# Kernel optimization log

Hardware: AMD Instinct MI355X
Metric: run time of the kernel (lower is better)

## Reference

```python
"""Hybrid bidirectional encoder trunk (2 layers), applied with shared weights to two request batches.

Each layer (post-norm, DeepNorm):  x <- LayerNorm(ALPHA * x + W_out( g_a * A(x) + g_r * R(x) ))
  one combined input projection of x gives: q/k/v for 3 dilated head groups, attention SiLU gate,
  recurrent-branch input, recurrent SiLU gate, and the two per-channel merge-gate logits.
  A: LongNet-style dilated sliding-window attention, head groups (window, dilation) = (128,1),(512,4),(2048,16),
     keys gathered by stride (residue classes), +-window/2 tokens each side, T5 relative bias (shared table),
     groups combined per head slot with weights proportional to their softmax denominators; SiLU gated; projected to D_MODEL.
  R: centred width-4 depthwise conv, then forward and backward RG-LRU scans (separate gates / Lambda), summed; SiLU gated;
     projected to D_MODEL.
Inputs : x_prompt (BATCH, SEQ, D_MODEL), x_sample (DEC_BATCH, DEC_SEQ, D_MODEL), weights.
Outputs: (y_prompt (BATCH, SEQ, D_MODEL), y_sample (DEC_BATCH, DEC_SEQ, D_MODEL)).
"""
import jax, jax.numpy as jnp
from jax import lax
import numpy as np

D_MODEL = 2048
BATCH = 1
SEQ = 8192
DEPTH = 2
DEC_BATCH = 2
DEC_SEQ = 16384

HEAD_DIM = 128
HEADS_PER_GROUP = 4
DILATED_GROUPS = ((128, 1), (512, 4), (2048, 16))
N_GROUPS = len(DILATED_GROUPS)
N_ATTN_HEADS = N_GROUPS * HEADS_PER_GROUP
D_ATTN = N_ATTN_HEADS * HEAD_DIM
D_ATTN_OUT = HEADS_PER_GROUP * HEAD_DIM
Q_BLOCK = 64
NEG_INF = -1e30
D_RNN = D_MODEL
N_RNN_BLOCKS = 16
RNN_BLOCK = D_RNN // N_RNN_BLOCKS
CONV_WIDTH = 4
CONV_LEFT = 2
LRU_C = 8.0
REL_BUCKETS = 32
REL_MAX_DIST = 1024
ALPHA = (2.0 * DEPTH) ** 0.25
BETA = (8.0 * DEPTH) ** -0.25
LN_EPS = 1e-5
SPLITS = (D_ATTN, 2 * D_ATTN, 3 * D_ATTN, 3 * D_ATTN + D_ATTN_OUT,
          3 * D_ATTN + D_ATTN_OUT + D_RNN, 3 * D_ATTN + D_ATTN_OUT + 2 * D_RNN)
N_IN = 3 * D_ATTN + D_ATTN_OUT + 2 * D_RNN + 2 * D_MODEL


def t5_bucket(rel):
    """T5 bidirectional relative-position bucket for integer offsets rel = key - query (numpy, static)."""
    nb = REL_BUCKETS // 2
    max_exact = nb // 2
    ret = (rel > 0).astype(np.int32) * nb
    n = np.abs(rel)
    large = max_exact + (np.log(np.maximum(n, max_exact) / max_exact)
                         / np.log(REL_MAX_DIST / max_exact) * (nb - max_exact)).astype(np.int32)
    large = np.minimum(large, nb - 1)
    return (ret + np.where(n < max_exact, n, large)).astype(np.int32)


def layer_norm(x, g, b):
    xf = x.astype(jnp.float32)
    mu = jnp.mean(xf, -1, keepdims=True)
    var = jnp.mean(jnp.square(xf - mu), -1, keepdims=True)
    return ((xf - mu) * lax.rsqrt(var + LN_EPS) * g + b).astype(x.dtype)


def banded_attention(q, k, v, bias_tab, half):
    """Sliding-window attention, |i-j| <= half, on sequences q,k,v: (N, L, H, E).
    bias_tab: (2*half+1, H) bias per offset. Returns o (N, L, H, E) f32 and lse (N, L, H) f32."""
    N, L, H, E = q.shape
    nb = -(-L // Q_BLOCK)
    Lp = nb * Q_BLOCK
    W = Q_BLOCK + 2 * half
    qb = jnp.pad(q, ((0, 0), (0, Lp - L), (0, 0), (0, 0))).reshape(N, nb, Q_BLOCK, H, E)
    pad_kv = ((0, 0), (half, Lp - L + half), (0, 0), (0, 0))
    idx = np.arange(nb)[:, None] * Q_BLOCK + np.arange(W)[None, :]
    kb = jnp.pad(k, pad_kv)[:, idx]
    vb = jnp.pad(v, pad_kv)[:, idx].astype(jnp.float32)
    off = np.arange(W)[None, :] - half - np.arange(Q_BLOCK)[:, None]
    kpos = idx - half
    valid = (np.abs(off) <= half)[None] & ((kpos >= 0) & (kpos < L))[:, None, :]
    bias = jnp.transpose(bias_tab[np.clip(off, -half, half) + half], (2, 0, 1)).astype(jnp.float32)
    s = jnp.einsum('nbqhe,nbkhe->nbhqk', qb, kb, preferred_element_type=jnp.float32) * (E ** -0.5)
    s = jnp.where(valid[None, :, None], s + bias[None, None], NEG_INF)
    m = jnp.max(s, -1, keepdims=True)
    p = jnp.exp(s - m)
    den = jnp.sum(p, -1, keepdims=True)
    o = jnp.einsum('nbhqk,nbkhe->nbqhe', p, vb) / jnp.transpose(den, (0, 1, 3, 2, 4))
    lse = jnp.transpose((m + jnp.log(den))[..., 0], (0, 1, 3, 2))
    return o.reshape(N, Lp, H, E)[:, :L], lse.reshape(N, Lp, H)[:, :L]


def dilated_attention(q, k, v, rel_bias):
    """q,k,v: (B, S, N_ATTN_HEADS, E). Returns (B, S, HEADS_PER_GROUP, E)."""
    B, S, _, E = q.shape
    outs, lses = [], []
    for g, (window, dil) in enumerate(DILATED_GROUPS):
        half = window // (2 * dil)
        L = S // dil
        hs = slice(g * HEADS_PER_GROUP, (g + 1) * HEADS_PER_GROUP)
        tab = rel_bias[t5_bucket(np.arange(-half, half + 1) * dil)][:, hs]

        def split(t):
            return t[:, :, hs].reshape(B, L, dil, HEADS_PER_GROUP, E).transpose(0, 2, 1, 3, 4) \
                .reshape(B * dil, L, HEADS_PER_GROUP, E)

        o, lse = banded_attention(split(q), split(k), split(v), tab, half)
        outs.append(o.reshape(B, dil, L, HEADS_PER_GROUP, E).transpose(0, 2, 1, 3, 4)
                    .reshape(B, S, HEADS_PER_GROUP, E))
        lses.append(lse.reshape(B, dil, L, HEADS_PER_GROUP).transpose(0, 2, 1, 3)
                    .reshape(B, S, HEADS_PER_GROUP))
    wts = jax.nn.softmax(jnp.stack(lses), axis=0)
    return jnp.sum(wts[..., None] * jnp.stack(outs), axis=0)


def _lin_combine(c1, c2):
    a1, b1 = c1
    a2, b2 = c2
    return a1 * a2, a2 * b1 + b2


def rglru(xc, w_gate, b_gate, lam, reverse):
    """RG-LRU over positions. xc: (B, S, D_RNN) f32; w_gate (2, NB, RB, RB); b_gate (2, NB, RB); lam (D_RNN,)."""
    B, S, _ = xc.shape
    xb = xc.reshape(B, S, N_RNN_BLOCKS, RNN_BLOCK)
    gates = jax.nn.sigmoid(jnp.einsum('bsnc,gncd->gbsnd', xb, w_gate.astype(jnp.float32))
                           + b_gate.astype(jnp.float32)[:, None, None])
    r = gates[0].reshape(B, S, D_RNN)
    i = gates[1].reshape(B, S, D_RNN)
    log_a = -LRU_C * r * jax.nn.softplus(-lam.astype(jnp.float32))
    a = jnp.exp(log_a)
    b = jnp.sqrt(-jnp.expm1(2.0 * log_a)) * (i * xc)
    _, h = lax.associative_scan(_lin_combine, (a, b), axis=1, reverse=reverse)
    return h


def encoder_layer(x, w_in, b_in, conv_w, conv_b, lru_w, lru_b, lru_lam,
                  w_attn_o, w_rnn_o, w_out, ln_g, ln_b, rel_bias):
    B, S, _ = x.shape
    z = x @ w_in + b_in
    q, k, v, ga, xr, gr, gm = jnp.split(z, SPLITS, axis=-1)
    hshape = (B, S, N_ATTN_HEADS, HEAD_DIM)
    oa = dilated_attention(q.reshape(hshape), k.reshape(hshape), v.reshape(hshape), rel_bias)
    ya = (oa.reshape(B, S, D_ATTN_OUT).astype(x.dtype) * jax.nn.silu(ga)) @ w_attn_o
    xp = jnp.pad(xr, ((0, 0), (CONV_LEFT, CONV_WIDTH - 1 - CONV_LEFT), (0, 0)))
    xc = conv_b + sum(xp[:, j:j + S] * conv_w[j] for j in range(CONV_WIDTH))
    xc = xc.astype(jnp.float32)
    h = rglru(xc, lru_w[0], lru_b[0], lru_lam[0], False) + rglru(xc, lru_w[1], lru_b[1], lru_lam[1], True)
    yr = (h.astype(x.dtype) * jax.nn.silu(gr)) @ w_rnn_o
    g = jax.nn.sigmoid(gm).reshape(B, S, 2, D_MODEL)
    out = (g[:, :, 0] * ya + g[:, :, 1] * yr) @ w_out
    return layer_norm(ALPHA * x + out, ln_g, ln_b)


def setup_inputs(seed: int = 0) -> dict:
    key = jax.random.key(seed)
    ks = jax.random.split(key, 16)
    f32 = jnp.float32
    x_prompt = jax.random.normal(ks[0], (BATCH, SEQ, D_MODEL), f32)
    x_sample = jax.random.normal(ks[1], (DEC_BATCH, DEC_SEQ, D_MODEL), f32)
    w_in = jax.random.normal(ks[2], (DEPTH, D_MODEL, N_IN), f32) * D_MODEL ** -0.5
    w_in = w_in.at[:, :, 2 * D_ATTN:3 * D_ATTN].multiply(BETA)
    b_in = 0.01 * jax.random.normal(ks[3], (DEPTH, N_IN), f32)
    conv_w = jax.random.normal(ks[4], (DEPTH, CONV_WIDTH, D_RNN), f32) * CONV_WIDTH ** -0.5
    conv_b = 0.01 * jax.random.normal(ks[5], (DEPTH, D_RNN), f32)
    lru_w = jax.random.normal(ks[6], (DEPTH, 2, 2, N_RNN_BLOCKS, RNN_BLOCK, RNN_BLOCK), f32) * RNN_BLOCK ** -0.5
    lru_b = 0.01 * jax.random.normal(ks[7], (DEPTH, 2, 2, N_RNN_BLOCKS, RNN_BLOCK), f32)
    a_c = jax.random.uniform(ks[8], (DEPTH, 2, D_RNN), f32, minval=0.9, maxval=0.999)
    s = a_c ** (1.0 / LRU_C)
    lru_lam = jnp.log(s) - jnp.log1p(-s)
    w_attn_o = jax.random.normal(ks[9], (DEPTH, D_ATTN_OUT, D_MODEL), f32) * (D_ATTN_OUT ** -0.5) * BETA
    w_rnn_o = jax.random.normal(ks[10], (DEPTH, D_RNN, D_MODEL), f32) * (D_RNN ** -0.5) * BETA
    w_out = jax.random.normal(ks[11], (DEPTH, D_MODEL, D_MODEL), f32) * (D_MODEL ** -0.5) * BETA
    ln_g = 1.0 + 0.02 * jax.random.normal(ks[12], (DEPTH, D_MODEL), f32)
    ln_b = 0.02 * jax.random.normal(ks[13], (DEPTH, D_MODEL), f32)
    rel_bias = 0.1 * jax.random.normal(ks[14], (REL_BUCKETS, N_ATTN_HEADS), f32)
    return {"x_prompt": x_prompt, "x_sample": x_sample, "w_in": w_in, "b_in": b_in,
            "conv_w": conv_w, "conv_b": conv_b, "lru_w": lru_w, "lru_b": lru_b, "lru_lam": lru_lam,
            "w_attn_o": w_attn_o, "w_rnn_o": w_rnn_o, "w_out": w_out,
            "ln_g": ln_g, "ln_b": ln_b, "rel_bias": rel_bias}


def trunk(x, w_in, b_in, conv_w, conv_b, lru_w, lru_b, lru_lam, w_attn_o, w_rnn_o, w_out, ln_g, ln_b, rel_bias):
    for l in range(DEPTH):
        x = encoder_layer(x, w_in[l], b_in[l], conv_w[l], conv_b[l], lru_w[l], lru_b[l], lru_lam[l],
                          w_attn_o[l], w_rnn_o[l], w_out[l], ln_g[l], ln_b[l], rel_bias)
    return x


def reference(x_prompt, x_sample, w_in, b_in, conv_w, conv_b, lru_w, lru_b, lru_lam,
              w_attn_o, w_rnn_o, w_out, ln_g, ln_b, rel_bias):
    y_prompt = trunk(x_prompt, w_in, b_in, conv_w, conv_b, lru_w, lru_b, lru_lam,
                     w_attn_o, w_rnn_o, w_out, ln_g, ln_b, rel_bias)
    y_sample = trunk(x_sample, w_in, b_in, conv_w, conv_b, lru_w, lru_b, lru_lam,
                     w_attn_o, w_rnn_o, w_out, ln_g, ln_b, rel_bias)
    return (y_prompt, y_sample)
```

## Files before the change

### kernel.hip

```cpp
#include <hip/hip_runtime.h>
#include <hip/hip_cooperative_groups.h>
#include <cstdio>
#include <cstdint>
namespace cg = cooperative_groups;

#define LAS __attribute__((address_space(3)))
typedef unsigned short bf16_t;
typedef short bf16x8 __attribute__((ext_vector_type(8)));
typedef short s16x4 __attribute__((ext_vector_type(4)));
typedef float f32x4 __attribute__((ext_vector_type(4)));
typedef float f32x2 __attribute__((ext_vector_type(2)));
typedef unsigned u32x4 __attribute__((ext_vector_type(4)));
typedef unsigned u32x2 __attribute__((ext_vector_type(2)));

constexpr int DM = 2048, NIN = 13312, NTOK = 40960;
constexpr int C_Q = 0, C_K = 1536, C_V = 3072, C_GA = 4608, C_XR = 5120, C_GR = 7168, C_GM = 9216;
constexpr int C_TA = 1536;
constexpr int C_M = C_XR;
constexpr float ALPHA = 1.4142135623730951f, LN_EPS = 1e-5f;
constexpr float LOG2E = 1.4426950408889634f, LN2 = 0.6931471805599453f;

constexpr size_t MiB = 1u << 20;
constexpr size_t WS_BIAS = 1 * MiB, WS_WIN = 2 * MiB, WS_WA = 106 * MiB, WS_WR = 110 * MiB, WS_WO = 126 * MiB, WS_LW = 142 * MiB,
                 WS_XB = 146 * MiB, WS_Z = 306 * MiB, WS_LSE = 722 * MiB, WS_AGG = 723 * MiB, WS_CARRY = 731 * MiB, WS_END = 735 * MiB;
constexpr int LDS_BYTES = 147456;

__device__ const unsigned char T5B[3][129] = {
{11,11,11,11,11,11,11,11,11,11,11,11,11,11,11,10,10,10,10,10,10,10,10,10,10,10,10,10,10,10,10,10,10,10,10,10,10,10,9,9,9,9,9,9,9,9,9,9,9,9,8,8,8,8,8,8,8,7,6,5,4,3,2,1,0,17,18,19,20,21,22,23,24,24,24,24,24,24,24,25,25,25,25,25,25,25,25,25,25,25,25,26,26,26,26,26,26,26,26,26,26,26,26,26,26,26,26,26,26,26,26,26,26,26,27,27,27,27,27,27,27,27,27,27,27,27,27,27,27},
{13,13,13,13,13,13,13,13,13,13,13,13,13,13,13,13,13,13,13,13,13,13,13,12,12,12,12,12,12,12,12,12,12,12,12,12,12,12,12,12,12,12,11,11,11,11,11,11,11,11,11,11,10,10,10,10,10,10,9,9,9,8,8,4,0,20,24,24,25,25,25,26,26,26,26,26,26,27,27,27,27,27,27,27,27,27,27,28,28,28,28,28,28,28,28,28,28,28,28,28,28,28,28,28,28,28,29,29,29,29,29,29,29,29,29,29,29,29,29,29,29,29,29,29,29,29,29,29,29},
{15,15,15,15,15,15,15,15,15,15,15,15,15,15,15,15,15,15,15,15,15,15,15,15,15,15,15,15,15,15,14,14,14,14,14,14,14,14,14,14,14,14,14,14,14,13,13,13,13,13,13,13,13,13,12,12,12,12,12,11,11,10,10,9,0,25,26,26,27,27,28,28,28,28,28,29,29,29,29,29,29,29,29,29,30,30,30,30,30,30,30,30,30,30,30,30,30,30,30,31,31,31,31,31,31,31,31,31,31,31,31,31,31,31,31,31,31,31,31,31,31,31,31,31,31,31,31,31,31}};

__device__ __forceinline__ unsigned cvt_pk_bf16(float lo, float hi) { unsigned r; asm volatile("v_cvt_pk_bf16_f32 %0, %1, %2" : "=v"(r) : "v"(lo), "v"(hi)); return r; }
__device__ __forceinline__ float bf_lo(unsigned u) { return __uint_as_float(u << 16); }
__device__ __forceinline__ float bf_hi(unsigned u) { return __uint_as_float(u & 0xffff0000u); }
__device__ __forceinline__ float bf1(bf16_t u) { return __uint_as_float(((unsigned)u) << 16); }
__device__ __forceinline__ float sigm(float x) { return __builtin_amdgcn_rcpf(1.0f + __expf(-x)); }
__device__ __forceinline__ float silu(float x) { return x * sigm(x); }

namespace pg8 {
constexpr int BM = 256, BK = 64, HALF = 128, HTB = HALF * BK * 2, STAGE_BYTES = 8 * HTB, NXCD = 8, WGM = 8;
__host__ __device__ __forceinline__ int lds_byte(int r, int c) { const int st = (r >> 4) * 2 + (c >> 5), rr = r & 15, cc = c & 31, ob = rr * 64 + cc * 2; return st * 1024 + (ob ^ (((ob >> 9) & 1) << 5)); }
__host__ __device__ __forceinline__ void stage_rc(int b, int& R, int& C) { const int st = b / 1024, sb = b % 1024, swz = sb ^ (((sb >> 9) & 1) << 5); R = (st >> 1) * 16 + swz / 64; C = (st & 1) * 32 + (swz % 64) / 2; }
__host__ __device__ __forceinline__ int perm32(int rho) { const int n = rho >> 4, i = rho & 15; return 8 * (i >> 2) + 4 * n + (i & 3); }

struct Unit { int pm, pn; };
struct Gemm { const bf16_t* A; const bf16_t* Bt; int M, N, K, lda; };

struct StaticOrder {
    int nM, nN, nwg, G, c;
    __host__ __device__ void init(int M, int N, int G_, int c_) { nM = M / BM; nN = N / BM; nwg = nM * nN; G = G_; c = c_; }
    __host__ __device__ bool next(int i, Unit& u) const {
        const long L = (long)i * G + c; if (L >= nwg) return false;
        int wgid = (int)L; { const int q = nwg / NXCD, r = nwg % NXCD, xcd = wgid % NXCD, off = wgid / NXCD; wgid = (xcd < r ? xcd * (q + 1) : r * (q + 1) + (xcd - r) * q) + off; }
        const int nig = WGM * nN, gid = wgid / nig, fm = gid * WGM, gsz = (nM - fm) < WGM ? (nM - fm) : WGM;
        u.pm = fm + ((wgid % nig) % gsz); u.pn = (wgid % nig) / gsz; return true;
    }
};

struct EpiIn {
    bf16_t* O; int ldc; const float* bias;
    __device__ __forceinline__ void operator()(const f32x4 (&acc)[2][2][4][2], const Unit& u, int wr, int wc, int fr, int fq) const {
        const int row0 = u.pm * BM + wr * 64 + fr; const int col0 = u.pn * BM + wc * 32 + 8 * fq;
        f32x4 bv[2][2];
#pragma unroll
        for (int bj = 0; bj < 2; ++bj)
#pragma unroll
            for (int n = 0; n < 2; ++n) bv[bj][n] = *(const f32x4*)(bias + col0 + bj * HALF + 4 * n);
#pragma unroll
        for (int ai = 0; ai < 2; ++ai)
#pragma unroll
            for (int m = 0; m < 4; ++m) { bf16_t* rowp = O + (size_t)(row0 + ai * HALF + m * 16) * ldc + col0;
#pragma unroll
                for (int bj = 0; bj < 2; ++bj) { const f32x4 v0 = acc[ai][bj][m][0] + bv[bj][0], v1 = acc[ai][bj][m][1] + bv[bj][1];
                    u32x4 w; w.x = cvt_pk_bf16(v0[0], v0[1]); w.y = cvt_pk_bf16(v0[2], v0[3]); w.z = cvt_pk_bf16(v1[0], v1[1]); w.w = cvt_pk_bf16(v1[2], v1[3]);
                    *(u32x4*)(rowp + bj * HALF) = w; } }
    }
};
struct EpiGateA {
    bf16_t* Z;
    __device__ __forceinline__ void operator()(const f32x4 (&acc)[2][2][4][2], const Unit& u, int wr, int wc, int fr, int fq) const {
        const int row0 = u.pm * BM + wr * 64 + fr; const int col0 = u.pn * BM + wc * 32 + 8 * fq;
#pragma unroll
        for (int ai = 0; ai < 2; ++ai)
#pragma unroll
            for (int m = 0; m < 4; ++m) { bf16_t* zr = Z + (size_t)(row0 + ai * HALF + m * 16) * NIN + col0;
#pragma unroll
                for (int bj = 0; bj < 2; ++bj) { const f32x4 v0 = acc[ai][bj][m][0], v1 = acc[ai][bj][m][1];
                    const u32x4 g = *(const u32x4*)(zr + C_GM + bj * HALF);
                    u32x4 w; w.x = cvt_pk_bf16(v0[0] * sigm(bf_lo(g.x)), v0[1] * sigm(bf_hi(g.x))); w.y = cvt_pk_bf16(v0[2] * sigm(bf_lo(g.y)), v0[3] * sigm(bf_hi(g.y)));
                    w.z = cvt_pk_bf16(v1[0] * sigm(bf_lo(g.z)), v1[1] * sigm(bf_hi(g.z))); w.w = cvt_pk_bf16(v1[2] * sigm(bf_lo(g.w)), v1[3] * sigm(bf_hi(g.w)));
                    *(u32x4*)(zr + C_TA + bj * HALF) = w; } }
    }
};
struct EpiGateR {
    bf16_t* Z;
    __device__ __forceinline__ void operator()(const f32x4 (&acc)[2][2][4][2], const Unit& u, int wr, int wc, int fr, int fq) const {
        const int row0 = u.pm * BM + wr * 64 + fr; const int col0 = u.pn * BM + wc * 32 + 8 * fq;
#pragma unroll
        for (int ai = 0; ai < 2; ++ai)
#pragma unroll
            for (int m = 0; m < 4; ++m) { bf16_t* zr = Z + (size_t)(row0 + ai * HALF + m * 16) * NIN + col0;
#pragma unroll
                for (int bj = 0; bj < 2; ++bj) { const f32x4 v0 = acc[ai][bj][m][0], v1 = acc[ai][bj][m][1];
                    const u32x4 g = *(const u32x4*)(zr + C_GM + DM + bj * HALF);
                    const u32x4 t = *(const u32x4*)(zr + C_TA + bj * HALF);
                    u32x4 w; w.x = cvt_pk_bf16(bf_lo(t.x) + v0[0] * sigm(bf_lo(g.x)), bf_hi(t.x) + v0[1] * sigm(bf_hi(g.x)));
                    w.y = cvt_pk_bf16(bf_lo(t.y) + v0[2] * sigm(bf_lo(g.y)), bf_hi(t.y) + v0[3] * sigm(bf_hi(g.y)));
                    w.z = cvt_pk_bf16(bf_lo(t.z) + v1[0] * sigm(bf_lo(g.z)), bf_hi(t.z) + v1[1] * sigm(bf_hi(g.z)));
                    w.w = cvt_pk_bf16(bf_lo(t.w) + v1[2] * sigm(bf_lo(g.w)), bf_hi(t.w) + v1[3] * sigm(bf_hi(g.w)));
                    *(u32x4*)(zr + C_M + bj * HALF) = w; } }
    }
};
struct EpiRes {
    const float* xin; float* out;
    __device__ __forceinline__ void operator()(const f32x4 (&acc)[2][2][4][2], const Unit& u, int wr, int wc, int fr, int fq) const {
        const int row0 = u.pm * BM + wr * 64 + fr; const int col0 = u.pn * BM + wc * 32 + 8 * fq;
#pragma unroll
        for (int ai = 0; ai < 2; ++ai)
#pragma unroll
            for (int m = 0; m < 4; ++m) { const size_t off = (size_t)(row0 + ai * HALF + m * 16) * DM + col0;
#pragma unroll
                for (int bj = 0; bj < 2; ++bj) {
                    const f32x4 x0 = *(const f32x4*)(xin + off + bj * HALF), x1 = *(const f32x4*)(xin + off + bj * HALF + 4);
                    const f32x4 o0 = x0 * ALPHA + acc[ai][bj][m][0], o1 = x1 * ALPHA + acc[ai][bj][m][1];
                    *(f32x4*)(out + off + bj * HALF) = o0; *(f32x4*)(out + off + bj * HALF + 4) = o1; } }
    }
};

template <class Epi>
__device__ __forceinline__ void gemm_phase(LAS unsigned char* lds, const Gemm g, const StaticOrder& S, const Epi& E) {
    int tid = threadIdx.x; asm volatile("" : "+v"(tid));
    const int wid = __builtin_amdgcn_readfirstlane(tid >> 6), lane = tid & 63, wr = wid >> 2, wc = wid & 3, fr = lane & 15, fq = lane >> 4;
    const int K = g.K, nt = K / BK, lda = g.lda;
    unsigned voffA[2], voffB[2];
#pragma unroll
    for (int i = 0; i < 2; ++i) { int R, C; stage_rc(tid * 16 + i * 8192, R, C); const int Rb = (R & ~31) + perm32(R & 31);
        voffA[i] = (unsigned)(R * lda + C) * 2u; voffB[i] = (unsigned)(Rb * K + C) * 2u; }
    const size_t kstep = (size_t)(BK * 2);
    const size_t hstepA = (size_t)HALF * lda * 2, hstepB = (size_t)HALF * K * 2;
    const size_t tstepA = 2 * hstepA, tstepB = 2 * hstepB;
    const unsigned ldsw = (unsigned)wid * 1024u;
    const int aoff = lds_byte(wr * 64 + fr, fq * 8), boff = lds_byte(wc * 32 + fr, fq * 8);
#define PG8_SA(b, h) (((b) * 2 + (h)) * HTB)
#define PG8_SB(b, h) ((4 + (b) * 2 + (h)) * HTB)
#define PG8_STAGE(bufoff, gbase, voff) do { _Pragma("unroll") for (int _i = 0; _i < 2; ++_i) \
        __builtin_amdgcn_global_load_lds((const unsigned*)((const char*)(gbase) + (voff)[_i]), (LAS unsigned*)(lds + (bufoff) + ldsw + _i * 8192), 16, 0, 0); } while (0)
#define PG8_LDA(dst, b, h) do { _Pragma("unroll") for (int m = 0; m < 4; ++m) _Pragma("unroll") for (int k = 0; k < 2; ++k) dst[m][k] = *(const LAS bf16x8*)(lds + PG8_SA(b, h) + aoff + m * 2048 + k * 1024); } while (0)
#define PG8_LDB(dst, b, h) do { _Pragma("unroll") for (int n = 0; n < 2; ++n) _Pragma("unroll") for (int k = 0; k < 2; ++k) dst[n][k] = *(const LAS bf16x8*)(lds + PG8_SB(b, h) + boff + n * 2048 + k * 1024); } while (0)
#define PG8_MMA(ai, bj, At, Bt) do { __builtin_amdgcn_s_setprio(1); _Pragma("unroll") for (int m = 0; m < 4; ++m) _Pragma("unroll") for (int n = 0; n < 2; ++n) _Pragma("unroll") for (int k = 0; k < 2; ++k) \
        acc[ai][bj][m][n] = __builtin_amdgcn_mfma_f32_16x16x32_bf16(Bt[n][k], At[m][k], acc[ai][bj][m][n], 0, 0, 0); __builtin_amdgcn_s_setprio(0); } while (0)
#define PG8_WAIT_V(n) asm volatile("s_waitcnt vmcnt(" #n ")" ::: "memory")
#define PG8_WAIT_L(n) asm volatile("s_waitcnt lgkmcnt(" #n ")" ::: "memory")
#define PG8_BAR __builtin_amdgcn_s_barrier()
#define PG8_SCHED __builtin_amdgcn_sched_barrier(0)
    Unit cur, nxt; int ui = 0;
    if (!S.next(0, cur)) return;
    f32x4 acc[2][2][4][2];
#pragma unroll
    for (int a = 0; a < 2; ++a)
#pragma unroll
        for (int b = 0; b < 2; ++b)
#pragma unroll
            for (int m = 0; m < 4; ++m)
#pragma unroll
                for (int n = 0; n < 2; ++n) acc[a][b][m][n] = (f32x4){0.f, 0.f, 0.f, 0.f};
    bf16x8 At[4][2], B0[2][2], B1[2][2];
    const char* cA = (const char*)g.A + (size_t)cur.pm * tstepA; const char* cB = (const char*)g.Bt + (size_t)cur.pn * tstepB;
    PG8_STAGE(PG8_SB(0, 0), cB, voffB); PG8_STAGE(PG8_SB(0, 1), cB + hstepB, voffB); PG8_STAGE(PG8_SA(0, 0), cA, voffA); PG8_STAGE(PG8_SA(0, 1), cA + hstepA, voffA);
    if (wr == 1) PG8_BAR;
    PG8_WAIT_V(2); PG8_BAR;
    PG8_STAGE(PG8_SB(1, 0), cB + kstep, voffB); PG8_STAGE(PG8_SA(1, 0), cA + kstep, voffA); PG8_STAGE(PG8_SB(1, 1), cB + hstepB + kstep, voffB);
    PG8_WAIT_V(6); PG8_BAR;
    for (;;) {
        const bool has_next = S.next(ui + 1, nxt);
        const char* nA = has_next ? (const char*)g.A + (size_t)nxt.pm * tstepA : cA; const char* nB = has_next ? (const char*)g.Bt + (size_t)nxt.pn * tstepB : cB;
        for (int t = 0; t < nt; t += 2) {
            const bool last = (t == nt - 2);
            const char* a1 = cA + (size_t)(t + 1) * kstep;
            const char* a2 = last ? nA : cA + (size_t)(t + 2) * kstep; const char* b2 = last ? nB : cB + (size_t)(t + 2) * kstep;
            const char* a3 = a2 + kstep; const char* b3 = b2 + kstep;
            PG8_LDB(B0, 0, 0); PG8_LDB(B1, 0, 1); PG8_SCHED; PG8_LDA(At, 0, 0); PG8_STAGE(PG8_SA(1, 1), a1 + hstepA, voffA);
            PG8_WAIT_V(8); PG8_WAIT_L(0); PG8_BAR; PG8_MMA(0, 0, At, B0); PG8_MMA(0, 1, At, B1); PG8_BAR; PG8_SCHED;
            PG8_LDA(At, 0, 1); PG8_STAGE(PG8_SB(0, 0), b2, voffB); PG8_STAGE(PG8_SB(0, 1), b2 + hstepB, voffB); PG8_STAGE(PG8_SA(0, 0), a2, voffA);
            PG8_WAIT_V(8); PG8_WAIT_L(0); PG8_BAR; PG8_MMA(1, 0, At, B0); PG8_MMA(1, 1, At, B1); PG8_BAR; PG8_SCHED;
            PG8_LDB(B0, 1, 0); PG8_LDB(B1, 1, 1); PG8_SCHED; PG8_LDA(At, 1, 0); PG8_STAGE(PG8_SA(0, 1), a2 + hstepA, voffA);
            PG8_WAIT_V(8); PG8_WAIT_L(0); PG8_BAR; PG8_MMA(0, 0, At, B0); PG8_MMA(0, 1, At, B1); PG8_BAR; PG8_SCHED;
            PG8_LDA(At, 1, 1); PG8_STAGE(PG8_SB(1, 0), b3, voffB); PG8_STAGE(PG8_SB(1, 1), b3 + hstepB, voffB); PG8_STAGE(PG8_SA(1, 0), a3, voffA);
            PG8_WAIT_V(8); PG8_WAIT_L(0); PG8_BAR; PG8_MMA(1, 0, At, B0); PG8_MMA(1, 1, At, B1); PG8_BAR; PG8_SCHED;
        }
        if (wr == 0) PG8_BAR;
        E(acc, cur, wr, wc, fr, fq);
        if (!has_next) break;
#pragma unroll
        for (int a = 0; a < 2; ++a)
#pragma unroll
            for (int b = 0; b < 2; ++b)
#pragma unroll
                for (int m = 0; m < 4; ++m)
#pragma unroll
                    for (int n = 0; n < 2; ++n) acc[a][b][m][n] = (f32x4){0.f, 0.f, 0.f, 0.f};
        cur = nxt; cA = nA; cB = nB; ++ui;
        if (wr == 1) PG8_BAR;
    }
    PG8_WAIT_V(0);
    PG8_BAR;
#undef PG8_SA
#undef PG8_SB
#undef PG8_STAGE
#undef PG8_LDA
#undef PG8_LDB
#undef PG8_MMA
#undef PG8_WAIT_V
#undef PG8_WAIT_L
#undef PG8_BAR
#undef PG8_SCHED
}
}

__device__ __forceinline__ unsigned f2bf(float f) { unsigned u = __builtin_bit_cast(unsigned, f); return (u + 0x7fffu + ((u >> 16) & 1u)) >> 16; }
__device__ __forceinline__ unsigned pk2(float lo, float hi) { return f2bf(lo) | (f2bf(hi) << 16); }
__device__ __forceinline__ void p0_transpose_item(const float* W, int K, int N, bf16_t* WT, LAS float* scr, int item, int lane) {
    const int nblk = N / 32, kb = item / nblk, nb = item % nblk, k0 = 64 * kb, n0 = 32 * nb;
#pragma unroll 8
    for (int i = 0; i < 32; ++i) { const int kk = 2 * i + (lane >> 5); scr[kk * 33 + (lane & 31)] = W[(size_t)(k0 + kk) * N + n0 + (lane & 31)]; }
    asm volatile("s_waitcnt lgkmcnt(0)" ::: "memory");
    const int c = lane & 7;
#pragma unroll
    for (int j = 0; j < 4; ++j) { const int n = (lane >> 3) + 8 * j; const LAS float* s = scr + (8 * c) * 33 + n;
        u32x4 o; o.x = pk2(s[0 * 33], s[1 * 33]); o.y = pk2(s[2 * 33], s[3 * 33]); o.z = pk2(s[4 * 33], s[5 * 33]); o.w = pk2(s[6 * 33], s[7 * 33]);
        *(u32x4*)(WT + (size_t)(n0 + n) * K + k0 + 8 * c) = o; }
    asm volatile("s_waitcnt lgkmcnt(0)" ::: "memory");
}

constexpr int KVS = 272;
constexpr int LDS_K = 0, LDS_V = 256 * KVS, LDS_SB = 2 * 256 * KVS;
__device__ __forceinline__ void attn_phase(LAS unsigned char* lds, bf16_t* Z, int S, float* lse, const float* biasTab, int bid, int G) {
    int tid = threadIdx.x; asm volatile("" : "+v"(tid));
    const int lane = tid & 63, w = __builtin_amdgcn_readfirstlane(tid >> 6), l15 = lane & 15, quad = lane >> 4;
    const int nunits = 12 * (S >> 7);
    for (int u = bid; u < nunits; u += G) {
        const int hd = u % 12, rest = u / 12, g = hd >> 2, dsh = 2 * g;
        const int Lsub = S >> dsh, cpr = Lsub >> 7, r = rest / cpr, jc = rest - r * cpr, j0 = jc << 7;
        {
            const int c = tid & 15, rbase = tid >> 4;
            u32x4 kk[8], vv[8];
#pragma unroll
            for (int it = 0; it < 8; ++it) { const int i = rbase + 32 * it, j = j0 - 64 + i; const bool ok = (j >= 0) && (j < Lsub);
                const int jcl = ok ? j : 0; const bf16_t* p = Z + ((size_t)((jcl << dsh) + r)) * NIN + hd * 128 + c * 8;
                u32x4 a = *(const u32x4*)(p + C_K), b = *(const u32x4*)(p + C_V);
                if (!ok) { a = (u32x4){0u, 0u, 0u, 0u}; b = a; }
                kk[it] = a; vv[it] = b; }
#pragma unroll
            for (int it = 0; it < 8; ++it) { const int i = rbase + 32 * it;
                *(LAS u32x4*)(lds + LDS_K + i * KVS + c * 16) = kk[it]; *(LAS u32x4*)(lds + LDS_V + i * KVS + c * 16) = vv[it]; }
            if (tid < 129) ((LAS float*)(lds + LDS_SB))[tid] = biasTab[hd * 129 + tid];
        }
        const int jq = j0 + 16 * w + l15; const size_t tokq = ((size_t)jq << dsh) + r;
        bf16_t* qrow = Z + tokq * NIN + hd * 128;
        bf16x8 qf[4];
#pragma unroll
        for (int ks = 0; ks < 4; ++ks) qf[ks] = *(const bf16x8*)(qrow + ks * 32 + quad * 8);
        __syncthreads();
        f32x4 sacc[9];
        const LAS unsigned char* kbase = lds + LDS_K + (16 * w + l15) * KVS + quad * 16;
#pragma unroll
        for (int kt = 0; kt < 9; ++kt) { f32x4 a4 = (f32x4){0.f, 0.f, 0.f, 0.f};
#pragma unroll
            for (int ks = 0; ks < 4; ++ks) { const bf16x8 a = *(const LAS bf16x8*)(kbase + kt * 16 * KVS + ks * 64); a4 = __builtin_amdgcn_mfma_f32_16x16x32_bf16(a, qf[ks], a4, 0, 0, 0); }
            sacc[kt] = a4; }
        const float sc = 0.08838834764831845f * LOG2E;
        const LAS float* sb = (const LAS float*)(lds + LDS_SB);
        float mx = -1e30f;
#pragma unroll
        for (int kt = 0; kt < 9; ++kt)
#pragma unroll
            for (int i = 0; i < 4; ++i) { const int c = 16 * kt + 4 * quad + i, o64 = c - l15, jk = j0 + 16 * w - 64 + c;
                const bool valid = (o64 >= 0) && (o64 <= 128) && (jk >= 0) && (jk < Lsub);
                const int oc = o64 < 0 ? 0 : (o64 > 128 ? 128 : o64);
                const float s = valid ? (sacc[kt][i] * sc + sb[oc]) : -1e30f;
                sacc[kt][i] = s; mx = fmaxf(mx, s); }
        mx = fmaxf(mx, __shfl_xor(mx, 16)); mx = fmaxf(mx, __shfl_xor(mx, 32));
        float den = 0.f;
#pragma unroll
        for (int kt = 0; kt < 9; ++kt)
#pragma unroll
            for (int i = 0; i < 4; ++i) { const float p = __builtin_amdgcn_exp2f(sacc[kt][i] - mx); sacc[kt][i] = p; den += p; }
        den += __shfl_xor(den, 16); den += __shfl_xor(den, 32);
        bf16x8 pb[5];
#pragma unroll
        for (int s = 0; s < 5; ++s) { const f32x4 lo = sacc[2 * s]; const f32x4 hi = (2 * s + 1 < 9) ? sacc[(2 * s + 1 < 9) ? 2 * s + 1 : 8] : (f32x4){0.f, 0.f, 0.f, 0.f};
            u32x4 pk; pk.x = cvt_pk_bf16(lo[0], lo[1]); pk.y = cvt_pk_bf16(lo[2], lo[3]); pk.z = cvt_pk_bf16(hi[0], hi[1]); pk.w = cvt_pk_bf16(hi[2], hi[3]);
            pb[s] = __builtin_bit_cast(bf16x8, pk); }
        f32x4 oacc[8];
        const LAS unsigned char* vbase = lds + LDS_V + (16 * w + 4 * quad + (l15 >> 2)) * KVS + (l15 & 3) * 8;
#pragma unroll
        for (int dt = 0; dt < 8; ++dt) { f32x4 o4 = (f32x4){0.f, 0.f, 0.f, 0.f};
#pragma unroll
            for (int s = 0; s < 5; ++s) {
                const s16x4 lo = __builtin_bit_cast(s16x4, __builtin_amdgcn_ds_read_tr16_b64_v4i16((LAS s16x4*)(vbase + (s * 32) * KVS + dt * 32)));
                s16x4 hi = (s16x4){0, 0, 0, 0};
                if (s < 4) hi = __builtin_bit_cast(s16x4, __builtin_amdgcn_ds_read_tr16_b64_v4i16((LAS s16x4*)(vbase + (s * 32 + 16) * KVS + dt * 32)));
                const bf16x8 a = (bf16x8){lo[0], lo[1], lo[2], lo[3], hi[0], hi[1], hi[2], hi[3]};
                o4 = __builtin_amdgcn_mfma_f32_16x16x32_bf16(a, pb[s], o4, 0, 0, 0); }
            oacc[dt] = o4; }
        const float inv = 1.0f / den;
#pragma unroll
        for (int dt = 0; dt < 8; ++dt) { u32x2 o2; o2.x = cvt_pk_bf16(oacc[dt][0] * inv, oacc[dt][1] * inv); o2.y = cvt_pk_bf16(oacc[dt][2] * inv, oacc[dt][3] * inv);
            *(u32x2*)(qrow + 16 * dt + 4 * quad) = o2; }
        if (quad == 0) lse[tokq * 12 + hd] = (mx + __log2f(den)) * LN2;
        __syncthreads();
    }
}

__device__ __forceinline__ void combine_phase(bf16_t* Z, int S, const float* lse, int bid, int G) {
    int tid = threadIdx.x; asm volatile("" : "+v"(tid));
    const int lane = tid & 63, gw = bid * 8 + (tid >> 6), NGW = G * 8;
    const int h = lane >> 4, dc = lane & 15;
    for (int row = gw; row < S; row += NGW) {
        bf16_t* zr = Z + (size_t)row * NIN;
        const float l0 = lse[(size_t)row * 12 + h], l1 = lse[(size_t)row * 12 + 4 + h], l2 = lse[(size_t)row * 12 + 8 + h];
        const float m = fmaxf(l0, fmaxf(l1, l2));
        float e0 = __expf(l0 - m), e1 = __expf(l1 - m), e2 = __expf(l2 - m); const float inv = 1.0f / (e0 + e1 + e2); e0 *= inv; e1 *= inv; e2 *= inv;
        const u32x4 a = *(const u32x4*)(zr + (0 + h) * 128 + dc * 8), b = *(const u32x4*)(zr + (4 + h) * 128 + dc * 8), c = *(const u32x4*)(zr + (8 + h) * 128 + dc * 8);
        const u32x4 ga = *(const u32x4*)(zr + C_GA + h * 128 + dc * 8);
        u32x4 o;
#define CMB(f) o.f = cvt_pk_bf16((e0 * bf_lo(a.f) + e1 * bf_lo(b.f) + e2 * bf_lo(c.f)) * silu(bf_lo(ga.f)), (e0 * bf_hi(a.f) + e1 * bf_hi(b.f) + e2 * bf_hi(c.f)) * silu(bf_hi(ga.f)))
        CMB(x); CMB(y); CMB(z); CMB(w);
#undef CMB
        *(u32x4*)(zr + C_GA + h * 128 + dc * 8) = o;
    }
}

constexpr int XCF_STRIDE = 132, LDS_XCF = 0, LDS_XCB = 64 * XCF_STRIDE * 4, LDS_CW = LDS_XCB + 64 * KVS;
__device__ __forceinline__ float sigm2(float x) { return __builtin_amdgcn_rcpf(1.0f + __builtin_amdgcn_exp2f(x * -LOG2E)); }
template <int PASS>
__device__ __forceinline__ void lru_phase(LAS unsigned char* lds, bf16_t* Z, int S, const float* convw, const float* convb, const bf16_t* LWt, const float* lrub, const float* lam,
                                          f32x2* __restrict__ AGG, const float* __restrict__ CARRY, int bid, int G) {
    int tid = threadIdx.x; asm volatile("" : "+v"(tid));
    const int lane = tid & 63, w = __builtin_amdgcn_readfirstlane(tid >> 6), l15 = lane & 15, quad = lane >> 4;
    LAS float* xcf = (LAS float*)(lds + LDS_XCF);
    LAS float* cw = (LAS float*)(lds + LDS_CW);
    const int nb16 = G >> 4, n = bid & 15, cfirst = bid >> 4, NC = S >> 6;
    if (cfirst >= nb16) return;
    const int chl = 16 * w + l15, ch = n * 128 + chl;
    for (int i = tid; i < 5 * 128; i += 512) { const int j = i >> 7, ci = i & 127; cw[i] = (j < 4) ? convw[j * DM + n * 128 + ci] : convb[n * 128 + ci]; }
    bf16x8 bw[2][2][4]; float br[2], bi[2], k8[2];
#pragma unroll
    for (int dir = 0; dir < 2; ++dir) {
#pragma unroll
        for (int gt = 0; gt < 2; ++gt)
#pragma unroll
            for (int ks = 0; ks < 4; ++ks) bw[dir][gt][ks] = *(const bf16x8*)(LWt + ((size_t)(((dir * 2 + gt) * 16 + n) * 128 + chl)) * 128 + ks * 32 + quad * 8);
        br[dir] = lrub[((dir * 2 + 0) * 16 + n) * 128 + chl]; bi[dir] = lrub[((dir * 2 + 1) * 16 + n) * 128 + chl];
        k8[dir] = -8.0f * LOG2E * log1pf(__expf(-lam[dir * DM + ch]));
    }
    __syncthreads();
    for (int c = cfirst; c < NC; c += nb16) {
        const int t0 = c * 64;
#pragma unroll
        for (int k = 0; k < 2; ++k) { const int item = tid + 512 * k, tt = item >> 4, cc = item & 15;
            f32x4 x0 = *(const LAS f32x4*)(cw + 4 * 128 + cc * 8), x1 = *(const LAS f32x4*)(cw + 4 * 128 + cc * 8 + 4);
#pragma unroll
            for (int j = 0; j < 4; ++j) { const int row = t0 + tt + j - 2;
                if (row >= 0 && row < S) { const u32x4 x = *(const u32x4*)(Z + (size_t)row * NIN + C_XR + n * 128 + cc * 8);
                    const f32x4 w0 = *(const LAS f32x4*)(cw + j * 128 + cc * 8), w1 = *(const LAS f32x4*)(cw + j * 128 + cc * 8 + 4);
                    x0[0] += bf_lo(x.x) * w0[0]; x0[1] += bf_hi(x.x) * w0[1]; x0[2] += bf_lo(x.y) * w0[2]; x0[3] += bf_hi(x.y) * w0[3];
                    x1[0] += bf_lo(x.z) * w1[0]; x1[1] += bf_hi(x.z) * w1[1]; x1[2] += bf_lo(x.w) * w1[2]; x1[3] += bf_hi(x.w) * w1[3]; } }
            *(LAS f32x4*)(xcf + tt * XCF_STRIDE + cc * 8) = x0; *(LAS f32x4*)(xcf + tt * XCF_STRIDE + cc * 8 + 4) = x1;
            u32x4 pk; pk.x = cvt_pk_bf16(x0[0], x0[1]); pk.y = cvt_pk_bf16(x0[2], x0[3]); pk.z = cvt_pk_bf16(x1[0], x1[1]); pk.w = cvt_pk_bf16(x1[2], x1[3]);
            *(LAS u32x4*)(lds + LDS_XCB + tt * KVS + cc * 16) = pk; }
        __syncthreads();
        float hsum[4][4];
#pragma unroll
        for (int dir = 0; dir < 2; ++dir) {
            f32x4 ga[2][4];
#pragma unroll
            for (int mt = 0; mt < 4; ++mt) { ga[0][mt] = (f32x4){0.f, 0.f, 0.f, 0.f}; ga[1][mt] = (f32x4){0.f, 0.f, 0.f, 0.f};
#pragma unroll
                for (int ks = 0; ks < 4; ++ks) { const bf16x8 a = *(const LAS bf16x8*)(lds + LDS_XCB + (16 * mt + l15) * KVS + ks * 64 + quad * 16);
                    ga[0][mt] = __builtin_amdgcn_mfma_f32_16x16x32_bf16(a, bw[dir][0][ks], ga[0][mt], 0, 0, 0);
                    ga[1][mt] = __builtin_amdgcn_mfma_f32_16x16x32_bf16(a, bw[dir][1][ks], ga[1][mt], 0, 0, 0); } }
            float av[4][4], bv[4][4];
#pragma unroll
            for (int mt = 0; mt < 4; ++mt)
#pragma unroll
                for (int i = 0; i < 4; ++i) { const float rg = sigm2(ga[0][mt][i] + br[dir]), ig = sigm2(ga[1][mt][i] + bi[dir]);
                    const float xcv = xcf[(16 * mt + 4 * quad + i) * XCF_STRIDE + chl];
                    const float av_ = __builtin_amdgcn_exp2f(k8[dir] * rg);
                    av[mt][i] = av_; bv[mt][i] = __builtin_amdgcn_sqrtf(fmaxf(1.0f - av_ * av_, 0.f)) * (ig * xcv); }
            float H = 0.f, Ptot = 1.f;
            if (PASS == 1) H = CARRY[(size_t)(c * 2 + dir) * DM + ch];
            if (dir == 0) {
#pragma unroll
                for (int mt = 0; mt < 4; ++mt) {
                    float As = av[mt][0] * av[mt][1] * av[mt][2] * av[mt][3];
                    float Bs = ((bv[mt][0] * av[mt][1] + bv[mt][1]) * av[mt][2] + bv[mt][2]) * av[mt][3] + bv[mt][3];
                    float Ap = __shfl_up(As, 16), Bp = __shfl_up(Bs, 16); if (quad >= 1) { Bs = As * Bp + Bs; As = Ap * As; }
                    Ap = __shfl_up(As, 32); Bp = __shfl_up(Bs, 32); if (quad >= 2) { Bs = As * Bp + Bs; As = Ap * As; }
                    float Ae = __shfl_up(As, 16), Be = __shfl_up(Bs, 16); if (quad == 0) { Ae = 1.f; Be = 0.f; }
                    const float At = __shfl(As, 48 + l15), Bt = __shfl(Bs, 48 + l15);
                    float h = Ae * H + Be; H = At * H + Bt; Ptot *= At;
#pragma unroll
                    for (int i = 0; i < 4; ++i) { h = av[mt][i] * h + bv[mt][i]; hsum[mt][i] = h; }
                }
            } else {
#pragma unroll
                for (int mt = 3; mt >= 0; --mt) {
                    float As = av[mt][3] * av[mt][2] * av[mt][1] * av[mt][0];
                    float Bs = ((bv[mt][3] * av[mt][2] + bv[mt][2]) * av[mt][1] + bv[mt][1]) * av[mt][0] + bv[mt][0];
                    float Ap = __shfl_down(As, 16), Bp = __shfl_down(Bs, 16); if (quad <= 2) { Bs = As * Bp + Bs; As = Ap * As; }
                    Ap = __shfl_down(As, 32); Bp = __shfl_down(Bs, 32); if (quad <= 1) { Bs = As * Bp + Bs; As = Ap * As; }
                    float Ae = __shfl_down(As, 16), Be = __shfl_down(Bs, 16); if (quad == 3) { Ae = 1.f; Be = 0.f; }
                    const float At = __shfl(As, l15), Bt = __shfl(Bs, l15);
                    float h = Ae * H + Be; H = At * H + Bt; Ptot *= At;
#pragma unroll
                    for (int i = 3; i >= 0; --i) { h = av[mt][i] * h + bv[mt][i]; hsum[mt][i] += h; }
                }
            }
            if (PASS == 0) { if (quad == 0) AGG[(size_t)(c * 2 + dir) * DM + ch] = (f32x2){Ptot, H}; }
        }
        if (PASS == 1) {
            __syncthreads();
#pragma unroll
            for (int mt = 0; mt < 4; ++mt)
#pragma unroll
                for (int i = 0; i < 4; ++i) xcf[(16 * mt + 4 * quad + i) * XCF_STRIDE + chl] = hsum[mt][i];
            __syncthreads();
#pragma unroll
            for (int k = 0; k < 2; ++k) { const int item = tid + 512 * k, tt = item >> 4, cc = item & 15;
                const f32x4 h0 = *(const LAS f32x4*)(xcf + tt * XCF_STRIDE + cc * 8), h1 = *(const LAS f32x4*)(xcf + tt * XCF_STRIDE + cc * 8 + 4);
                bf16_t* p = Z + (size_t)(t0 + tt) * NIN + C_GR + n * 128 + cc * 8;
                const u32x4 g = *(const u32x4*)p;
                u32x4 o; o.x = cvt_pk_bf16(h0[0] * silu(bf_lo(g.x)), h0[1] * silu(bf_hi(g.x))); o.y = cvt_pk_bf16(h0[2] * silu(bf_lo(g.y)), h0[3] * silu(bf_hi(g.y)));
                o.z = cvt_pk_bf16(h1[0] * silu(bf_lo(g.z)), h1[1] * silu(bf_hi(g.z))); o.w = cvt_pk_bf16(h1[2] * silu(bf_lo(g.w)), h1[3] * silu(bf_hi(g.w)));
                *(u32x4*)p = o; }
        }
        __syncthreads();
    }
}

__device__ __forceinline__ void carry_phase(LAS unsigned char* lds, const f32x2* __restrict__ AGG, float* __restrict__ CARRY, int S, int bid, int G) {
    int tid = threadIdx.x; asm volatile("" : "+v"(tid));
    const int NC = S >> 6, SEG = NC >> 4, seg = tid >> 5, cl = tid & 31;
    LAS f32x2* sagg = (LAS f32x2*)lds;
    for (int cb = bid; cb < (2 * DM) / 32; cb += G) {
        const int chain = cb * 32 + cl, dir = chain >> 11, ch = chain & (DM - 1);
        float Ae[16], Be[16]; float A = 1.f, B = 0.f;
#pragma unroll
        for (int k = 0; k < 16; ++k) { Ae[k] = A; Be[k] = B;
            if (k < SEG) { const int p = seg * SEG + k, c = dir ? (NC - 1 - p) : p; const f32x2 ab = AGG[(size_t)(c * 2 + dir) * DM + ch]; B = ab.x * B + ab.y; A = ab.x * A; } }
        sagg[seg * 32 + cl] = (f32x2){A, B};
        __syncthreads();
        float h = 0.f;
        for (int s2 = 0; s2 < seg; ++s2) { const f32x2 ab = sagg[s2 * 32 + cl]; h = ab.x * h + ab.y; }
#pragma unroll
        for (int k = 0; k < 16; ++k) if (k < SEG) { const int p = seg * SEG + k, c = dir ? (NC - 1 - p) : p; CARRY[(size_t)(c * 2 + dir) * DM + ch] = Ae[k] * h + Be[k]; }
        __syncthreads();
    }
}

__device__ __forceinline__ void ln_phase(float* io, bf16_t* xb, int S, const float* lng, const float* lnb, int bid, int G) {
    int tid = threadIdx.x; asm volatile("" : "+v"(tid));
    const int lane = tid & 63, gw = bid * 8 + (tid >> 6), NGW = G * 8;
    f32x4 gv[8], bv[8];
#pragma unroll
    for (int j = 0; j < 8; ++j) { gv[j] = ((const f32x4*)lng)[lane + 64 * j]; bv[j] = ((const f32x4*)lnb)[lane + 64 * j]; }
    for (int row = gw; row < S; row += NGW) {
        f32x4* p = (f32x4*)(io + (size_t)row * DM);
        f32x4 v[8]; float s = 0.f;
#pragma unroll
        for (int j = 0; j < 8; ++j) { v[j] = p[lane + 64 * j]; s += (v[j][0] + v[j][1]) + (v[j][2] + v[j][3]); }
#pragma unroll
        for (int o = 1; o < 64; o <<= 1) s += __shfl_xor(s, o);
        const float mean = s * (1.0f / DM); float q = 0.f;
#pragma unroll
        for (int j = 0; j < 8; ++j) { v[j] = v[j] - mean; q += (v[j][0] * v[j][0] + v[j][1] * v[j][1]) + (v[j][2] * v[j][2] + v[j][3] * v[j][3]); }
#pragma unroll
        for (int o = 1; o < 64; o <<= 1) q += __shfl_xor(q, o);
        const float rstd = 1.0f / sqrtf(q * (1.0f / DM) + LN_EPS);
#pragma unroll
        for (int j = 0; j < 8; ++j) { const f32x4 y = v[j] * rstd * gv[j] + bv[j]; p[lane + 64 * j] = y;
            if (xb) { u32x2 o2; o2.x = cvt_pk_bf16(y[0], y[1]); o2.y = cvt_pk_bf16(y[2], y[3]); ((u32x2*)(xb + (size_t)row * DM))[lane + 64 * j] = o2; } }
    }
}

struct Args { const float* in[15]; float* out; unsigned char* ws; };

__global__ void __launch_bounds__(512, 2) fwd_kernel(Args a) {
    extern __shared__ __attribute__((aligned(16))) unsigned char lds_raw[];
    LAS unsigned char* lds = (LAS unsigned char*)lds_raw;
    cg::grid_group grid = cg::this_grid();
    const int tid = threadIdx.x, lane = tid & 63, wave = __builtin_amdgcn_readfirstlane(tid >> 6);
    const int G = gridDim.x, bid = blockIdx.x;
    const int gw = bid * 8 + wave, NGW = G * 8;
    unsigned char* ws = a.ws;
    float* biasTab = (float*)(ws + WS_BIAS);
    bf16_t* WIN = (bf16_t*)(ws + WS_WIN); bf16_t* WA = (bf16_t*)(ws + WS_WA); bf16_t* WR = (bf16_t*)(ws + WS_WR); bf16_t* WO = (bf16_t*)(ws + WS_WO); bf16_t* LW = (bf16_t*)(ws + WS_LW);
    bf16_t* XB = (bf16_t*)(ws + WS_XB); bf16_t* Z = (bf16_t*)(ws + WS_Z);
    float* LSE = (float*)(ws + WS_LSE); f32x2* AGG = (f32x2*)(ws + WS_AGG); float* CARRY = (float*)(ws + WS_CARRY);

    {
        LAS float* scr = (LAS float*)(lds + wave * 16384);
        constexpr int I_IN = (DM / 64) * (NIN / 32), I_A = (512 / 64) * (DM / 32), I_R = (DM / 64) * (DM / 32), I_L = 2 * 4;
        constexpr int NITEMS = 2 * I_IN + 2 * I_A + 4 * I_R + 128 * I_L;
        for (int it = gw; it < NITEMS; it += NGW) {
            int r = it;
            if (r < 2 * I_IN) { const int l = r / I_IN; p0_transpose_item(a.in[2] + (size_t)l * DM * NIN, DM, NIN, WIN + (size_t)l * NIN * DM, scr, r % I_IN, lane); continue; } r -= 2 * I_IN;
            if (r < 2 * I_A) { const int l = r / I_A; p0_transpose_item(a.in[9] + (size_t)l * 512 * DM, 512, DM, WA + (size_t)l * DM * 512, scr, r % I_A, lane); continue; } r -= 2 * I_A;
            if (r < 2 * I_R) { const int l = r / I_R; p0_transpose_item(a.in[10] + (size_t)l * DM * DM, DM, DM, WR + (size_t)l * DM * DM, scr, r % I_R, lane); continue; } r -= 2 * I_R;
            if (r < 2 * I_R) { const int l = r / I_R; p0_transpose_item(a.in[11] + (size_t)l * DM * DM, DM, DM, WO + (size_t)l * DM * DM, scr, r % I_R, lane); continue; } r -= 2 * I_R;
            { const int mtx = r / I_L; p0_transpose_item(a.in[6] + (size_t)mtx * 16384, 128, 128, LW + (size_t)mtx * 16384, scr, r % I_L, lane); }
        }
        const int gt = bid * 512 + tid, GT = G * 512;
        for (int i = gt; i < NTOK * (DM / 8); i += GT) {
            const size_t e = (size_t)i * 8; const float* src = (e < (size_t)8192 * DM) ? (a.in[0] + e) : (a.in[1] + (e - (size_t)8192 * DM));
            const f32x4 x0 = *(const f32x4*)src, x1 = *(const f32x4*)(src + 4);
            u32x4 o; o.x = cvt_pk_bf16(x0[0], x0[1]); o.y = cvt_pk_bf16(x0[2], x0[3]); o.z = cvt_pk_bf16(x1[0], x1[1]); o.w = cvt_pk_bf16(x1[2], x1[3]);
            *(u32x4*)(XB + e) = o;
        }
        for (int i = gt; i < 12 * 129; i += GT) { const int hd = i / 129, k = i % 129; biasTab[i] = a.in[14][(int)T5B[hd >> 2][k] * 12 + hd] * LOG2E; }
    }
    grid.sync();

#pragma nounroll
    for (int step = 0; step < 6; ++step) {
        const int l = step / 3, b = step - 3 * l;
        const int S = (b == 0) ? 8192 : 16384; const int rowoff = (b == 0) ? 0 : 8192 + (b - 1) * 16384;
        float* outb = a.out + (size_t)rowoff * DM;
        { pg8::Gemm g{XB + (size_t)rowoff * DM, WIN + (size_t)l * NIN * DM, S, NIN, DM, DM}; pg8::StaticOrder so; so.init(S, NIN, G, bid);
          pg8::EpiIn E{Z, NIN, a.in[3] + (size_t)l * NIN}; pg8::gemm_phase<pg8::EpiIn>(lds, g, so, E); }
        grid.sync();
        attn_phase(lds, Z, S, LSE, biasTab, bid, G);
        lru_phase<0>(lds, Z, S, a.in[4] + (size_t)l * 4 * DM, a.in[5] + (size_t)l * DM, LW + (size_t)l * 64 * 16384, a.in[7] + (size_t)l * 64 * 128, a.in[8] + (size_t)l * 2 * DM, AGG, CARRY, bid, G);
        grid.sync();
        carry_phase(lds, AGG, CARRY, S, bid, G);
        grid.sync();
        lru_phase<1>(lds, Z, S, a.in[4] + (size_t)l * 4 * DM, a.in[5] + (size_t)l * DM, LW + (size_t)l * 64 * 16384, a.in[7] + (size_t)l * 64 * 128, a.in[8] + (size_t)l * 2 * DM, AGG, CARRY, bid, G);
        combine_phase(Z, S, LSE, bid, G);
        grid.sync();
        { pg8::Gemm g{Z + C_GA, WA + (size_t)l * DM * 512, S, DM, 512, NIN}; pg8::StaticOrder so; so.init(S, DM, G, bid);
          pg8::EpiGateA E{Z}; pg8::gemm_phase<pg8::EpiGateA>(lds, g, so, E); }
        { pg8::Gemm g{Z + C_GR, WR + (size_t)l * DM * DM, S, DM, DM, NIN}; pg8::StaticOrder so; so.init(S, DM, G, bid);
          pg8::EpiGateR E{Z}; pg8::gemm_phase<pg8::EpiGateR>(lds, g, so, E); }
        grid.sync();
        { const float* xin = (l == 0) ? ((b == 0) ? a.in[0] : a.in[1] + (size_t)(b - 1) * 16384 * DM) : outb;
          pg8::Gemm g{Z + C_M, WO + (size_t)l * DM * DM, S, DM, DM, NIN}; pg8::StaticOrder so; so.init(S, DM, G, bid);
          pg8::EpiRes E{xin, outb}; pg8::gemm_phase<pg8::EpiRes>(lds, g, so, E); }
        grid.sync();
        ln_phase(outb, (l == 0) ? (XB + (size_t)rowoff * DM) : (bf16_t*)nullptr, S, a.in[12] + (size_t)l * DM, a.in[13] + (size_t)l * DM, bid, G);
    }
}

extern "C" void kernel_launch(void* const* d_in, const int* in_sizes, int n_in, void* d_out, int out_size, void* d_ws, size_t ws_size, hipStream_t stream) {
    static int grid = 0;
    if (grid == 0) {
        if (n_in != 15 || out_size != NTOK * DM || ws_size < WS_END) { fprintf(stderr, "kernel_launch: unexpected shapes (n_in %d out %d ws %zu)\n", n_in, out_size, ws_size); grid = -1; return; }
        int dev = 0, cus = 0, per_cu = 0;
        (void)hipGetDevice(&dev);
        (void)hipDeviceGetAttribute(&cus, hipDeviceAttributeMultiprocessorCount, dev);
        (void)hipFuncSetAttribute((const void*)fwd_kernel, hipFuncAttributeMaxDynamicSharedMemorySize, LDS_BYTES);
        (void)hipOccupancyMaxActiveBlocksPerMultiprocessor(&per_cu, (const void*)fwd_kernel, 512, LDS_BYTES);
        if (per_cu < 1) per_cu = 1;
        grid = cus * per_cu;
    }
    if (grid < 0) return;
    Args a{};
    for (int i = 0; i < 15; ++i) a.in[i] = (const float*)d_in[i];
    a.out = (float*)d_out; a.ws = (unsigned char*)d_ws;
    void* args[] = {&a};
    hipError_t e = hipLaunchCooperativeKernel((const void*)fwd_kernel, dim3(grid), dim3(512), args, LDS_BYTES, stream);
    if (e != hipSuccess) fprintf(stderr, "cooperative launch failed: %s (grid %d)\n", hipGetErrorString(e), grid);
}
```

Baseline: 8.690 ms.

## Replace cooperative grid syncs with hierarchical per-XCD atomic barrier

Swaps the grid.sync() calls in the layer loop for a custom two-level barrier. Blocks first count arrivals per XCD (chiplet), then one leader per XCD joins a top-level counter, which cuts cross-die atomic traffic at each grid-wide synchronisation. The barrier words live in the workspace and are zeroed by block 0 before the first grid.sync. It adds spin-wait timeouts and relies on hardware-register XCC ids and relaxed atomics with explicit fences, which raises correctness risk if memory ordering is subtly wrong.

```diff
diff --git a/kernel.hip b/kernel.hip
--- a/kernel.hip
+++ b/kernel.hip
@@ -484,6 +484,68 @@
     }
 }
 
+
+#define XB_TMO      128
+#define XB_XCNT(j)  (256  + 64 * (j))
+#define XB_XSUB(j)  (1280 + 64 * (j))
+#define XB_XGEN(j)  (2304 + 64 * (j))
+#define XB_TOP      3328
+#define XB_TOPGEN   3392
+#define XCD_BAR_WORDS 3456
+#define XB_SPIN_CAP (1u << 22)
+__device__ __forceinline__ unsigned xb_ld(unsigned* p)              { return __hip_atomic_load(p, __ATOMIC_RELAXED, __HIP_MEMORY_SCOPE_AGENT); }
+__device__ __forceinline__ unsigned xb_add(unsigned* p, unsigned v) { return __hip_atomic_fetch_add(p, v, __ATOMIC_RELAXED, __HIP_MEMORY_SCOPE_AGENT); }
+__device__ __forceinline__ unsigned xb_xcc_id() { return (unsigned)__builtin_amdgcn_s_getreg((3 << 11) | 20) & 0xFu; }
+#define XB_SPIN(cond, bar) do { unsigned _sp = 0; while (cond) { __builtin_amdgcn_s_sleep(1); \
+    if ((++_sp & 255u) == 0u) { if (xb_ld(&(bar)[XB_TMO])) break; if (_sp > XB_SPIN_CAP) { atomicAdd(&(bar)[XB_TMO], 1u); break; } } } } while (0)
+struct XcdBarrier { unsigned* bar; unsigned x; volatile LAS unsigned* st; };
+__device__ __forceinline__ XcdBarrier xcd_barrier_post(unsigned* bar, volatile LAS unsigned* st) {
+    XcdBarrier b; b.bar = bar; b.x = xb_xcc_id(); b.st = st;
+    if (threadIdx.x == 0) (void)xb_add(&bar[XB_XCNT(b.x)], 1u);
+    return b;
+}
+__device__ __forceinline__ void xcd_barrier_complete(unsigned* bar, unsigned x, unsigned& nloc, unsigned& nx) {
+    const unsigned G = gridDim.x * gridDim.y * gridDim.z;
+    unsigned sum, cnt, mine, sp = 0u;
+    for (;;) {
+        sum = 0u; cnt = 0u; mine = 0u;
+#pragma unroll
+        for (unsigned j = 0; j < 16; ++j) { const unsigned c = xb_ld(&bar[XB_XCNT(j)]); sum += c; cnt += (c > 0u) ? 1u : 0u; mine = (j == x) ? c : mine; }
+        if (sum == G) break;
+        __builtin_amdgcn_s_sleep(1);
+        if ((++sp & 255u) == 0u) { if (xb_ld(&bar[XB_TMO])) break; if (sp > XB_SPIN_CAP) { atomicAdd(&bar[XB_TMO], 1u); break; } }
+    }
+    nloc = mine > 0u ? mine : 1u; nx = cnt > 0u ? cnt : 1u;
+}
+__device__ __forceinline__ void xcd_barrier(const XcdBarrier& b) {
+    asm volatile("s_waitcnt vmcnt(0)" ::: "memory");
+    __syncthreads();
+    if (threadIdx.x == 0) {
+        unsigned* bar = b.bar;
+        __builtin_amdgcn_s_waitcnt(0);
+        unsigned nloc = b.st[0], nx = b.st[1];
+        if (nloc == 0u) { xcd_barrier_complete(bar, b.x, nloc, nx); b.st[0] = nloc; b.st[1] = nx; }
+        const unsigned old = xb_add(&bar[XB_XSUB(b.x)], 1u);
+        const unsigned gen = old / nloc;
+        if (old + 1u == (gen + 1u) * nloc) {
+            __builtin_amdgcn_fence(__ATOMIC_RELEASE, "agent");
+            asm volatile("s_waitcnt vmcnt(0)" ::: "memory");
+            const unsigned og = xb_add(&bar[XB_TOP], 1u);
+            const unsigned tg = og / nx;
+            if (og + 1u == (tg + 1u) * nx) xb_add(&bar[XB_TOPGEN], 1u);
+            else XB_SPIN(xb_ld(&bar[XB_TOPGEN]) == tg, bar);
+            __builtin_amdgcn_fence(__ATOMIC_ACQUIRE, "agent");
+            xb_add(&bar[XB_XGEN(b.x)], 1u);
+            asm volatile("s_waitcnt vmcnt(0)" ::: "memory");
+        } else {
+            XB_SPIN(xb_ld(&bar[XB_XGEN(b.x)]) == gen, bar);
+            __builtin_amdgcn_fence(__ATOMIC_ACQUIRE, "agent");
+            asm volatile("s_waitcnt vmcnt(0)" ::: "memory");
+        }
+    }
+    __syncthreads();
+}
+
 struct Args { const float* in[15]; float* out; unsigned char* ws; };
 
 __global__ void __launch_bounds__(512, 2) fwd_kernel(Args a) {
@@ -499,6 +561,10 @@
     bf16_t* XB = (bf16_t*)(ws + WS_XB); bf16_t* Z = (bf16_t*)(ws + WS_Z);
     float* LSE = (float*)(ws + WS_LSE); f32x2* AGG = (f32x2*)(ws + WS_AGG); float* CARRY = (float*)(ws + WS_CARRY);
 
+    unsigned* barw = (unsigned*)ws;
+    volatile LAS unsigned* bst = (volatile LAS unsigned*)(lds + LDS_BYTES - 64);
+    if (bid == 0) { for (int i = tid; i < XCD_BAR_WORDS; i += 512) __hip_atomic_store(barw + i, 0u, __ATOMIC_RELAXED, __HIP_MEMORY_SCOPE_AGENT); }
+    if (tid == 0) { bst[0] = 0u; bst[1] = 0u; }
     {
         LAS float* scr = (LAS float*)(lds + wave * 16384);
         constexpr int I_IN = (DM / 64) * (NIN / 32), I_A = (512 / 64) * (DM / 32), I_R = (DM / 64) * (DM / 32), I_L = 2 * 4;
@@ -520,7 +586,9 @@
         }
         for (int i = gt; i < 12 * 129; i += GT) { const int hd = i / 129, k = i % 129; biasTab[i] = a.in[14][(int)T5B[hd >> 2][k] * 12 + hd] * LOG2E; }
     }
+    __threadfence();
     grid.sync();
+    const XcdBarrier xbar = xcd_barrier_post(barw, bst);
 
 #pragma nounroll
     for (int step = 0; step < 6; ++step) {
@@ -529,24 +597,24 @@
         float* outb = a.out + (size_t)rowoff * DM;
         { pg8::Gemm g{XB + (size_t)rowoff * DM, WIN + (size_t)l * NIN * DM, S, NIN, DM, DM}; pg8::StaticOrder so; so.init(S, NIN, G, bid);
           pg8::EpiIn E{Z, NIN, a.in[3] + (size_t)l * NIN}; pg8::gemm_phase<pg8::EpiIn>(lds, g, so, E); }
-        grid.sync();
+        xcd_barrier(xbar);
         attn_phase(lds, Z, S, LSE, biasTab, bid, G);
         lru_phase<0>(lds, Z, S, a.in[4] + (size_t)l * 4 * DM, a.in[5] + (size_t)l * DM, LW + (size_t)l * 64 * 16384, a.in[7] + (size_t)l * 64 * 128, a.in[8] + (size_t)l * 2 * DM, AGG, CARRY, bid, G);
-        grid.sync();
+        xcd_barrier(xbar);
         carry_phase(lds, AGG, CARRY, S, bid, G);
-        grid.sync();
+        xcd_barrier(xbar);
         lru_phase<1>(lds, Z, S, a.in[4] + (size_t)l * 4 * DM, a.in[5] + (size_t)l * DM, LW + (size_t)l * 64 * 16384, a.in[7] + (size_t)l * 64 * 128, a.in[8] + (size_t)l * 2 * DM, AGG, CARRY, bid, G);
         combine_phase(Z, S, LSE, bid, G);
-        grid.sync();
+        xcd_barrier(xbar);
         { pg8::Gemm g{Z + C_GA, WA + (size_t)l * DM * 512, S, DM, 512, NIN}; pg8::StaticOrder so; so.init(S, DM, G, bid);
           pg8::EpiGateA E{Z}; pg8::gemm_phase<pg8::EpiGateA>(lds, g, so, E); }
         { pg8::Gemm g{Z + C_GR, WR + (size_t)l * DM * DM, S, DM, DM, NIN}; pg8::StaticOrder so; so.init(S, DM, G, bid);
           pg8::EpiGateR E{Z}; pg8::gemm_phase<pg8::EpiGateR>(lds, g, so, E); }
-        grid.sync();
+        xcd_barrier(xbar);
         { const float* xin = (l == 0) ? ((b == 0) ? a.in[0] : a.in[1] + (size_t)(b - 1) * 16384 * DM) : outb;
           pg8::Gemm g{Z + C_M, WO + (size_t)l * DM * DM, S, DM, DM, NIN}; pg8::StaticOrder so; so.init(S, DM, G, bid);
           pg8::EpiRes E{xin, outb}; pg8::gemm_phase<pg8::EpiRes>(lds, g, so, E); }
-        grid.sync();
+        xcd_barrier(xbar);
         ln_phase(outb, (l == 0) ? (XB + (size_t)rowoff * DM) : (bf16_t*)nullptr, S, a.in[12] + (size_t)l * DM, a.in[13] + (size_t)l * DM, bid, G);
     }
 }
```

Result: faster. 8.188 ms (-5.8%).
